# Kernel tuning notes

Measured on AMD Instinct MI355X. Metric: run time of the kernel, lower is better.

## Reference

```python
"""Hybrid decoder trunk: short gated convolution layer(s) followed by differential-attention layer(s) that all read one shared K/V computed from the stream after the last short-conv layer.

Inputs:
  x          (BATCH, SEQ, D_MODEL) float32 residual stream
  positions  (BATCH, SEQ) int32 token positions (used by partial rotary)
  plus all learned parameters (see setup_inputs).
Output: (BATCH, SEQ, D_MODEL).

Each layer is post-norm with DeepNorm residual scaling:
  x <- LN(alpha * x + mixer(x));  x <- LN(alpha * x + conv_ffn(x)).
"""
import math
import jax, jax.numpy as jnp
from jax import lax

D_MODEL = 2048
BATCH = 4
SEQ = 4096
DEPTH = 2

N_A_LAYERS = DEPTH // 2
N_B_LAYERS = DEPTH - N_A_LAYERS
CONV_WIDTH = 3
D_FF = ((8 * D_MODEL // 3 + 255) // 256) * 256
DIFF_HEADS = D_MODEL // 256
DIFF_HEAD_DIM = D_MODEL // DIFF_HEADS // 2
V_HEAD_DIM = 2 * DIFF_HEAD_DIM
QK_WIDTH = DIFF_HEADS * 2 * DIFF_HEAD_DIM
V_WIDTH = DIFF_HEADS * V_HEAD_DIM
ROT_DIM = DIFF_HEAD_DIM // 4
ROPE_THETA = 500000.0
Q_BLOCK = 128
DEEPNORM_ALPHA = (2.0 * DEPTH) ** 0.25
DEEPNORM_BETA = (8.0 * DEPTH) ** -0.25
LN_EPS = 1e-5
SUBLN_EPS = 1e-5


def causal_dwconv(x, w):
    s = x.shape[1]
    xp = jnp.pad(x, ((0, 0), (CONV_WIDTH - 1, 0), (0, 0)))
    y = xp[:, 0:s] * w[0]
    for j in range(1, CONV_WIDTH):
        y = y + xp[:, j:j + s] * w[j]
    return y


def layer_norm(x, g, b):
    xf = x.astype(jnp.float32)
    mu = jnp.mean(xf, axis=-1, keepdims=True)
    var = jnp.mean(jnp.square(xf - mu), axis=-1, keepdims=True)
    y = (xf - mu) * lax.rsqrt(var + LN_EPS)
    return (y * g.astype(jnp.float32) + b.astype(jnp.float32)).astype(x.dtype)


def rms_norm(x, g):
    xf = x.astype(jnp.float32)
    y = xf * lax.rsqrt(jnp.mean(jnp.square(xf), axis=-1, keepdims=True) + SUBLN_EPS)
    return (y * g.astype(jnp.float32)).astype(x.dtype)


def rope_tables(positions):
    inv_freq = ROPE_THETA ** (-jnp.arange(0, ROT_DIM, 2, dtype=jnp.float32) / ROT_DIM)
    ang = positions.astype(jnp.float32)[..., None] * inv_freq
    return jnp.cos(ang), jnp.sin(ang)


def partial_rope(t, cos, sin):
    half = ROT_DIM // 2
    rot = t[..., :ROT_DIM].astype(jnp.float32)
    x1, x2 = rot[..., :half], rot[..., half:]
    c = cos[:, :, None, None, :]
    s = sin[:, :, None, None, :]
    rotated = jnp.concatenate([x1 * c - x2 * s, x2 * c + x1 * s], axis=-1).astype(t.dtype)
    return jnp.concatenate([rotated, t[..., ROT_DIM:]], axis=-1)


def short_conv_mixer(x, w_in, conv_w, w_out):
    b_gate, c_gate, xv = jnp.split(x @ w_in, 3, axis=-1)
    y = b_gate * causal_dwconv(c_gate * xv, conv_w)
    return y @ w_out


def conv_ffn(x, w_up, conv_w, conv_b, w_down):
    h = causal_dwconv(x @ w_up, conv_w) + conv_b
    g, u = jnp.split(h, 2, axis=-1)
    return (jax.nn.silu(g) * u) @ w_down


def shared_kv(x, w_k, w_v, cos, sin):
    bsz, s, _ = x.shape
    k = partial_rope((x @ w_k).reshape(bsz, s, DIFF_HEADS, 2, DIFF_HEAD_DIM), cos, sin)
    v = (x @ w_v).reshape(bsz, s, DIFF_HEADS, V_HEAD_DIM)
    return k, v


def diff_attention(x, k, v, cos, sin, w_q, lam, subln_g, w_o, lambda_init):
    bsz, s, _ = x.shape
    q = (x @ w_q).reshape(bsz, s, DIFF_HEADS, 2, DIFF_HEAD_DIM)
    q = partial_rope(q, cos, sin) * (DIFF_HEAD_DIM ** -0.5)
    lamf = lam.astype(jnp.float32)
    lam_full = (jnp.exp(jnp.sum(lamf[0] * lamf[1])) - jnp.exp(jnp.sum(lamf[2] * lamf[3]))
                + lambda_init)
    kpos = jnp.arange(s)
    neg = jnp.finfo(jnp.float32).min

    def block(i):
        start = i * Q_BLOCK
        qb = lax.dynamic_slice_in_dim(q, start, Q_BLOCK, axis=1)
        sc = jnp.einsum('bqhcd,bkhcd->bhcqk', qb, k).astype(jnp.float32)
        qpos = start + jnp.arange(Q_BLOCK)
        mask = kpos[None, :] <= qpos[:, None]
        p = jax.nn.softmax(jnp.where(mask, sc, neg), axis=-1)
        a = p[:, :, 0] - lam_full * p[:, :, 1]
        return jnp.einsum('bhqk,bkhe->bqhe', a.astype(v.dtype), v)

    o = lax.map(block, jnp.arange(s // Q_BLOCK))
    o = jnp.moveaxis(o, 0, 1).reshape(bsz, s, DIFF_HEADS, V_HEAD_DIM)
    o = rms_norm(o, subln_g) * (1.0 - lambda_init)
    return o.reshape(bsz, s, V_WIDTH) @ w_o


def setup_inputs(seed: int = 0) -> dict:
    key = jax.random.key(seed)
    ks = jax.random.split(key, 16)
    f32 = jnp.float32
    nrm = lambda k, shape: jax.random.normal(k, shape, dtype=f32)
    x = nrm(ks[0], (BATCH, SEQ, D_MODEL))
    positions = jnp.broadcast_to(jnp.arange(SEQ, dtype=jnp.int32), (BATCH, SEQ))
    ln_g = 1.0 + 0.02 * nrm(ks[1], (DEPTH, 2, D_MODEL))
    ln_b = 0.02 * nrm(ks[2], (DEPTH, 2, D_MODEL))
    a_w_in = nrm(ks[3], (N_A_LAYERS, D_MODEL, 3 * D_MODEL)) * D_MODEL ** -0.5
    a_conv_w = nrm(ks[4], (N_A_LAYERS, CONV_WIDTH, D_MODEL)) * CONV_WIDTH ** -0.5
    a_w_out = nrm(ks[5], (N_A_LAYERS, D_MODEL, D_MODEL)) * (D_MODEL ** -0.5 * DEEPNORM_BETA)
    kv_w_k = nrm(ks[6], (D_MODEL, QK_WIDTH)) * D_MODEL ** -0.5
    kv_w_v = nrm(ks[7], (D_MODEL, V_WIDTH)) * (D_MODEL ** -0.5 * DEEPNORM_BETA)
    b_w_q = nrm(ks[8], (N_B_LAYERS, D_MODEL, QK_WIDTH)) * D_MODEL ** -0.5
    b_lambda = 0.1 * nrm(ks[9], (N_B_LAYERS, 4, DIFF_HEAD_DIM))
    b_subln_g = 1.0 + 0.02 * nrm(ks[10], (N_B_LAYERS, V_HEAD_DIM))
    b_w_o = nrm(ks[11], (N_B_LAYERS, V_WIDTH, D_MODEL)) * (V_WIDTH ** -0.5 * DEEPNORM_BETA)
    ffn_w_up = nrm(ks[12], (DEPTH, D_MODEL, 2 * D_FF)) * D_MODEL ** -0.5
    ffn_conv_w = nrm(ks[13], (DEPTH, CONV_WIDTH, 2 * D_FF)) * CONV_WIDTH ** -0.5
    ffn_conv_b = 0.02 * nrm(ks[14], (DEPTH, 2 * D_FF))
    ffn_w_down = nrm(ks[15], (DEPTH, D_FF, D_MODEL)) * (D_FF ** -0.5 * DEEPNORM_BETA)
    return {'x': x, 'positions': positions, 'ln_g': ln_g, 'ln_b': ln_b,
            'a_w_in': a_w_in, 'a_conv_w': a_conv_w, 'a_w_out': a_w_out,
            'kv_w_k': kv_w_k, 'kv_w_v': kv_w_v,
            'b_w_q': b_w_q, 'b_lambda': b_lambda, 'b_subln_g': b_subln_g, 'b_w_o': b_w_o,
            'ffn_w_up': ffn_w_up, 'ffn_conv_w': ffn_conv_w, 'ffn_conv_b': ffn_conv_b,
            'ffn_w_down': ffn_w_down}


def reference(x, positions, ln_g, ln_b, a_w_in, a_conv_w, a_w_out, kv_w_k, kv_w_v,
              b_w_q, b_lambda, b_subln_g, b_w_o, ffn_w_up, ffn_conv_w, ffn_conv_b,
              ffn_w_down):
    cos, sin = rope_tables(positions)
    k_sh, v_sh = None, None
    for layer in range(DEPTH):
        if layer < N_A_LAYERS:
            mix = short_conv_mixer(x, a_w_in[layer], a_conv_w[layer], a_w_out[layer])
        else:
            j = layer - N_A_LAYERS
            if j == 0:
                k_sh, v_sh = shared_kv(x, kv_w_k, kv_w_v, cos, sin)
            lambda_init = 0.8 - 0.6 * math.exp(-0.3 * layer)
            mix = diff_attention(x, k_sh, v_sh, cos, sin, b_w_q[j], b_lambda[j],
                                 b_subln_g[j], b_w_o[j], lambda_init)
        x = layer_norm(DEEPNORM_ALPHA * x + mix, ln_g[layer, 0], ln_b[layer, 0])
        ffn = conv_ffn(x, ffn_w_up[layer], ffn_conv_w[layer], ffn_conv_b[layer], ffn_w_down[layer])
        x = layer_norm(DEEPNORM_ALPHA * x + ffn, ln_g[layer, 1], ln_b[layer, 1])
    return x
```

## Files before the change

kernel.hip:

```cpp
#include <hip/hip_runtime.h>
#include <hip/hip_bf16.h>
#include <hip/hip_cooperative_groups.h>
#include <cstdio>
#include <cstdint>
namespace cg = cooperative_groups;

extern __shared__ __attribute__((aligned(16))) unsigned char g_lds[];
constexpr int WTAB_OFF = 131072 + 16;
__device__ __forceinline__ int olane() { int l; asm volatile("v_mbcnt_lo_u32_b32 %0, -1, 0\n\tv_mbcnt_hi_u32_b32 %0, -1, %0" : "=v"(l)); return l; }
template <int M> __device__ __forceinline__ float swz_xor(float v, int lane) { return __builtin_bit_cast(float, __builtin_amdgcn_ds_bpermute((lane ^ M) << 2, __builtin_bit_cast(int, v))); }
template <int M> __device__ __forceinline__ float xadd(float v, int lane) { return v + swz_xor<M>(v, lane); }
__device__ __forceinline__ float wsum64(float v, int lane) { v = xadd<1>(v, lane); v = xadd<2>(v, lane); v = xadd<4>(v, lane); v = xadd<8>(v, lane); v = xadd<16>(v, lane); return xadd<32>(v, lane); }
__device__ __forceinline__ unsigned hwslot() { return (unsigned)__builtin_amdgcn_s_getreg((5 << 11) | 4) & 63u; }
__device__ __forceinline__ int otid() {
    const int wid = __builtin_amdgcn_readfirstlane(((volatile __attribute__((address_space(3))) int*)(g_lds + WTAB_OFF))[hwslot()]);
    return wid * 64 + olane();
}
#ifndef PG8_ALIGN
#define PG8_ALIGN true
#endif
#ifndef PG8_SP2
#define PG8_SP2 true
#endif
namespace pg8 {
#define PG8_LAS __attribute__((address_space(3)))
typedef unsigned short bf16_t;
typedef short bf16x8 __attribute__((ext_vector_type(8)));
typedef float f32x4 __attribute__((ext_vector_type(4)));
typedef unsigned u32x4 __attribute__((ext_vector_type(4)));
constexpr int BM = 256, BK = 64, HALF = 128, HTB = HALF * BK * 2  , STAGE_BYTES = 8 * HTB, NXCD = 8, WGM = 8;

__host__ __device__ __forceinline__ int lds_byte(int r, int c) { const int st = (r >> 4) * 2 + (c >> 5), rr = r & 15, cc = c & 31, ob = rr * 64 + cc * 2; return st * 1024 + (ob ^ (((ob >> 9) & 1) << 5)); }
__host__ __device__ __forceinline__ void stage_rc(int b, int& R, int& C) { const int st = b / 1024, sb = b % 1024, swz = sb ^ (((sb >> 9) & 1) << 5); R = (st >> 1) * 16 + swz / 64; C = (st & 1) * 32 + (swz % 64) / 2; }
__host__ __device__ __forceinline__ int perm32(int rho) { const int n = rho >> 4, i = rho & 15; return 8 * (i >> 2) + 4 * n + (i & 3); }

struct Unit { int pm, pn; };
struct Gemm { const bf16_t* A; const bf16_t* Bt; int M, N, K; };

struct StaticOrder {
    int nM, nN, nwg, G, c;
    __host__ __device__ void init(int M, int N, int G_, int c_) { nM = M / BM; nN = N / BM; nwg = nM * nN; G = G_; c = c_; }
    __host__ __device__ bool next(int i, Unit& u) const {
        const long L = (long)i * G + c; if (L >= nwg) return false;
        int wgid = (int)L; { const int q = nwg / NXCD, r = nwg % NXCD, xcd = wgid % NXCD, off = wgid / NXCD; wgid = (xcd < r ? xcd * (q + 1) : r * (q + 1) + (xcd - r) * q) + off; }
        const int nig = WGM * nN, gid = wgid / nig, fm = gid * WGM, gsz = (nM - fm) < WGM ? (nM - fm) : WGM;
        u.pm = fm + ((wgid % nig) % gsz); u.pn = (wgid % nig) / gsz; return true;
    }
    __device__ __forceinline__ void a_ready(const Unit&) const {}
    __device__ __forceinline__ void done(const Unit&) const {}
};
__device__ __forceinline__ unsigned cvt_pk_bf16(float lo, float hi) { unsigned r; asm volatile("v_cvt_pk_bf16_f32 %0, %1, %2" : "=v"(r) : "v"(lo), "v"(hi)); return r; }
typedef unsigned u32x2 __attribute__((ext_vector_type(2)));
typedef float f32x2 __attribute__((ext_vector_type(2)));
struct EpiBf16P {
    static constexpr bool PERM = true, AFTER_DRAIN = false;
    bf16_t* O; int ldc;
    const float* rcos; const float* rsin;
    static __device__ __forceinline__ float pull(int addr, float v) { return __builtin_bit_cast(float, __builtin_amdgcn_ds_bpermute(addr, __builtin_bit_cast(int, v))); }
    __device__ __forceinline__ void operator()(const f32x4 (&acc)[2][2][4][2], const Unit& u, int wr, int wc, int fr, int fq) const {
        const int row0 = u.pm * BM + wr * 64 + fr, col0 = u.pn * BM + wc * 32 + 8 * fq;
        const bool rope = rcos != nullptr && wc == 0 && u.pn < 16;
// ... 68 lines not shown
                f32x4 gv, bv; if (sp) { gv = *(const gf4*)(gp + cc); bv = *(const gf4*)(bbp + cc); }
                f32x4 bs[2][4];
#pragma unroll
                for (int ai = 0; ai < 2; ++ai)
#pragma unroll
                    for (int m = 0; m < 4; ++m) bs[ai][m] = *(const gf4*)(bp + (unsigned)((row0 + ai * HALF + m * 16) * ldc + cc));
#pragma unroll
                for (int ai = 0; ai < 2; ++ai)
#pragma unroll
                    for (int m = 0; m < 4; ++m) { f32x4 x = bs[ai][m];
                        if (sp) x = (x - st[ai][m].x) * st[ai][m].y * gv + bv;
                        *(gf4*)(op + (unsigned)((row0 + ai * HALF + m * 16) * ldc + cc)) = x * alpha + acc[ai][bj][m][n]; }
                asm volatile("" ::: "memory"); }
    }
};
struct EpiMix {
    static constexpr bool PERM = true, AFTER_DRAIN = false;
    const bf16_t* CV; bf16_t* Y; const float* cw;
    static __device__ __forceinline__ void up8(const u32x4 w, f32x4& lo, f32x4& hi) {
        lo = (f32x4){__uint_as_float(w.x << 16), __uint_as_float(w.x & 0xffff0000u), __uint_as_float(w.y << 16), __uint_as_float(w.y & 0xffff0000u)};
        hi = (f32x4){__uint_as_float(w.z << 16), __uint_as_float(w.z & 0xffff0000u), __uint_as_float(w.w << 16), __uint_as_float(w.w & 0xffff0000u)}; }
    __device__ __forceinline__ void operator()(const f32x4 (&acc)[2][2][4][2], const Unit& u, int wr, int wc, int fr, int fq) const {
        typedef u32x4 __attribute__((address_space(1))) gu4; typedef f32x4 __attribute__((address_space(1))) gf4;
        const bf16_t __attribute__((address_space(1)))* const cvp = (const bf16_t __attribute__((address_space(1)))*)CV;
        bf16_t __attribute__((address_space(1)))* const yp = (bf16_t __attribute__((address_space(1)))*)Y;
        const float __attribute__((address_space(1)))* const wp = (const float __attribute__((address_space(1)))*)cw;
        const int row0 = u.pm * BM + wr * 64 + fr;
#pragma unroll
        for (int bj = 0; bj < 2; ++bj) {
            const int ch = u.pn * BM + bj * HALF + wc * 32 + 8 * fq;
            const f32x4 w0a = *(const gf4*)(wp + ch), w0b = *(const gf4*)(wp + ch + 4), w1a = *(const gf4*)(wp + 2048 + ch), w1b = *(const gf4*)(wp + 2048 + ch + 4),
                        w2a = *(const gf4*)(wp + 4096 + ch), w2b = *(const gf4*)(wp + 4096 + ch + 4);
#pragma unroll
            for (int ai = 0; ai < 2; ++ai) {
                u32x4 c0[4], c1[4], c2[4];
#pragma unroll
                for (int m = 0; m < 4; ++m) { const int t = row0 + ai * HALF + m * 16; const unsigned off = (unsigned)(t * 2048 + ch);
                    c0[m] = *(const gu4*)(cvp + off);
                    c1[m] = (t & 4095) >= 1 ? *(const gu4*)(cvp + off - 2048) : (u32x4){0u, 0u, 0u, 0u};
                    c2[m] = (t & 4095) >= 2 ? *(const gu4*)(cvp + off - 4096) : (u32x4){0u, 0u, 0u, 0u}; }
#pragma unroll
                for (int m = 0; m < 4; ++m) { const int t = row0 + ai * HALF + m * 16;
                    f32x4 a0, b0, a1, b1, a2, b2; up8(c0[m], a0, b0); up8(c1[m], a1, b1); up8(c2[m], a2, b2);
                    const f32x4 ya = acc[ai][bj][m][0] * (w0a * a2 + w1a * a1 + w2a * a0), yb = acc[ai][bj][m][1] * (w0b * b2 + w1b * b1 + w2b * b0);
                    u32x4 w; w.x = cvt_pk_bf16(ya[0], ya[1]); w.y = cvt_pk_bf16(ya[2], ya[3]); w.z = cvt_pk_bf16(yb[0], yb[1]); w.w = cvt_pk_bf16(yb[2], yb[3]);
                    *(gu4*)(yp + (unsigned)(t * 2048 + ch)) = w; }
            }
        }
    }
};
template <int CTRL> __device__ __forceinline__ float dpp_ror(float v) { return __builtin_bit_cast(float, __builtin_amdgcn_update_dpp(0, __builtin_bit_cast(int, v), CTRL, 0xF, 0xF, false)); }
struct EpiConvGate {
    static constexpr bool PERM = true, AFTER_DRAIN = false;
    bf16_t* ACT; bf16_t* HALO; const float* cw; const float* cb;
    __device__ __forceinline__ void operator()(const f32x4 (&acc)[2][2][4][2], const Unit& u, int wr, int wc, int fr, int fq) const {
        constexpr int FF_ = 5632, N2 = 2 * FF_;
        typedef f32x4 __attribute__((address_space(1))) gf4; typedef u32x2 __attribute__((address_space(1))) gu2;
        const float __attribute__((address_space(1)))* const cwp = (const float __attribute__((address_space(1)))*)cw;
        const float __attribute__((address_space(1)))* const cbp = (const float __attribute__((address_space(1)))*)cb;
        bf16_t __attribute__((address_space(1)))* const actp = (bf16_t __attribute__((address_space(1)))*)ACT;
        bf16_t __attribute__((address_space(1)))* const halop = (bf16_t __attribute__((address_space(1)))*)HALO;
        const int chl = wc * 32 + 8 * fq;
        f32x4 wgv[2][3], wuv[2][3], bgv[2], buv[2];
#pragma unroll
        for (int n = 0; n < 2; ++n) { const unsigned ch = (unsigned)(u.pn * 128 + chl + 4 * n);
#pragma unroll
            for (int q = 0; q < 3; ++q) { wgv[n][q] = *(const gf4*)(cwp + q * N2 + ch); wuv[n][q] = *(const gf4*)(cwp + q * N2 + FF_ + ch); }
            bgv[n] = *(const gf4*)(cbp + ch); buv[n] = *(const gf4*)(cbp + FF_ + ch); }
#pragma unroll
        for (int n = 0; n < 2; ++n) {
            const int ch = u.pn * 128 + chl + 4 * n;
            const f32x4 wg0 = wgv[n][0], wg1 = wgv[n][1], wg2 = wgv[n][2], bg = bgv[n], wu0 = wuv[n][0], wu1 = wuv[n][1], wu2 = wuv[n][2], bu = buv[n];
#pragma unroll
            for (int ai = 0; ai < 2; ++ai) {
                const int rb = u.pm * BM + ai * HALF + wr * 64;
                f32x4 pg1 = {0.f, 0.f, 0.f, 0.f}, pg2 = pg1, pu1 = pg1, pu2 = pg1;
#pragma unroll
                for (int m = 0; m < 4; ++m) {
                    const f32x4 g = acc[ai][0][m][n], uu = acc[ai][1][m][n];
                    f32x4 rg1, rg2, ru1, ru2;
#pragma unroll
                    for (int j = 0; j < 4; ++j) { rg1[j] = dpp_ror<0x121>(g[j]); rg2[j] = dpp_ror<0x122>(g[j]); ru1[j] = dpp_ror<0x121>(uu[j]); ru2[j] = dpp_ror<0x122>(uu[j]); }
                    const f32x4 hg1 = fr >= 1 ? rg1 : pg1, hg2 = fr >= 2 ? rg2 : pg2, hu1 = fr >= 1 ? ru1 : pu1, hu2 = fr >= 2 ? ru2 : pu2;
                    const f32x4 gc = wg0 * hg2 + wg1 * hg1 + wg2 * g + bg, uc = wu0 * hu2 + wu1 * hu1 + wu2 * uu + bu;
                    f32x4 a;
#pragma unroll
                    for (int j = 0; j < 4; ++j) a[j] = gc[j] * __builtin_amdgcn_rcpf(1.0f + __builtin_amdgcn_exp2f(-1.4426950408889634f * gc[j])) * uc[j];
                    if (m > 0 || fr >= 2) { u32x2 w; w.x = cvt_pk_bf16(a[0], a[1]); w.y = cvt_pk_bf16(a[2], a[3]);
                        *(gu2*)(actp + (unsigned)((rb + m * 16 + fr) * FF_ + ch)) = w; }
                    if (m == 0 && fr < 2) { bf16_t __attribute__((address_space(1)))* hp = halop + (unsigned)(((rb >> 6) * 4 + 2 + fr) * N2 + u.pn * 256 + chl + 4 * n);
                        u32x2 hg, hu; hg.x = cvt_pk_bf16(g[0], g[1]); hg.y = cvt_pk_bf16(g[2], g[3]); hu.x = cvt_pk_bf16(uu[0], uu[1]); hu.y = cvt_pk_bf16(uu[2], uu[3]); *(gu2*)hp = hg; *(gu2*)(hp + 128) = hu; }
                    if (m == 3 && fr >= 14) { bf16_t __attribute__((address_space(1)))* hp = halop + (unsigned)(((rb >> 6) * 4 + (fr - 14)) * N2 + u.pn * 256 + chl + 4 * n);
                        u32x2 hg, hu; hg.x = cvt_pk_bf16(g[0], g[1]); hg.y = cvt_pk_bf16(g[2], g[3]); hu.x = cvt_pk_bf16(uu[0], uu[1]); hu.y = cvt_pk_bf16(uu[2], uu[3]); *(gu2*)hp = hg; *(gu2*)(hp + 128) = hu; }
                    pg1 = rg1; pg2 = rg2; pu1 = ru1; pu2 = ru2;
                }
            }
        }
    }
};
template <class Epi, class Sched, bool ALIGN_EPI = false, bool SP2 = false>
__device__ __forceinline__ void gemm_phase(PG8_LAS unsigned char* lds, const Gemm g, const Sched& S, const Epi& E) {
    const int tid = otid(), wid = __builtin_amdgcn_readfirstlane(tid >> 6), lane = tid & 63, wr = wid >> 2, wc = wid & 3, fr = lane & 15, fq = lane >> 4;
    const int K = g.K, nt = K / BK;
    unsigned voffA[2], voffB[2];
#pragma unroll
    for (int i = 0; i < 2; ++i) { int R, C; stage_rc(tid * 16 + i * 8192, R, C); const int Rb = Epi::PERM ? ((R & ~31) + perm32(R & 31)) : R;
        voffA[i] = (unsigned)(R * K + C) * 2u; voffB[i] = (unsigned)(Rb * K + C) * 2u; }
    const size_t kstep = (size_t)(BK * 2);
    const size_t hstep = (size_t)HALF * K * 2;
    const size_t tstep = 2 * hstep;
    const unsigned ldsw = (unsigned)wid * 1024u;
    const int aoff = lds_byte(wr * 64 + fr, fq * 8), boff = lds_byte(wc * 32 + fr, fq * 8);
#define PG8_SA(b, h) (((b) * 2 + (h)) * HTB)
#define PG8_SB(b, h) ((4 + (b) * 2 + (h)) * HTB)
#define PG8_STAGE(bufoff, gbase, voff) do { _Pragma("unroll") for (int _i = 0; _i < 2; ++_i) \
        __builtin_amdgcn_global_load_lds((const unsigned*)((const char*)(gbase) + (voff)[_i]), (PG8_LAS unsigned*)(lds + (bufoff) + ldsw + _i * 8192), 16, 0, 0); } while (0)
#define PG8_LDA(dst, b, h) do { _Pragma("unroll") for (int m = 0; m < 4; ++m) _Pragma("unroll") for (int k = 0; k < 2; ++k) dst[m][k] = *(const PG8_LAS bf16x8*)(lds + PG8_SA(b, h) + aoff + m * 2048 + k * 1024); } while (0)
#define PG8_LDB(dst, b, h) do { _Pragma("unroll") for (int n = 0; n < 2; ++n) _Pragma("unroll") for (int k = 0; k < 2; ++k) dst[n][k] = *(const PG8_LAS bf16x8*)(lds + PG8_SB(b, h) + boff + n * 2048 + k * 1024); } while (0)
#define PG8_MMA(ai, bj, At, Bt) do { __builtin_amdgcn_s_setprio(1); _Pragma("unroll") for (int m = 0; m < 4; ++m) _Pragma("unroll") for (int n = 0; n < 2; ++n) _Pragma("unroll") for (int k = 0; k < 2; ++k) \
        acc[ai][bj][m][n] = __builtin_amdgcn_mfma_f32_16x16x32_bf16(Bt[n][k], At[m][k], acc[ai][bj][m][n], 0, 0, 0); __builtin_amdgcn_s_setprio(0); } while (0)
#define PG8_WAIT_V(n) asm volatile("s_waitcnt vmcnt(" #n ")" ::: "memory")
#define PG8_WAIT_L(n) asm volatile("s_waitcnt lgkmcnt(" #n ")" ::: "memory")
#define PG8_BAR __builtin_amdgcn_s_barrier()
#define PG8_SCHED __builtin_amdgcn_sched_barrier(0)
    Unit cur, nxt; int ui = 0;
    if (!S.next(0, cur)) return;
    f32x4 acc[2][2][4][2];
#pragma unroll
    for (int a = 0; a < 2; ++a)
#pragma unroll
        for (int b = 0; b < 2; ++b)
#pragma unroll
            for (int m = 0; m < 4; ++m)
#pragma unroll
                for (int n = 0; n < 2; ++n) acc[a][b][m][n] = (f32x4){0.f, 0.f, 0.f, 0.f};
    bf16x8 At[4][2], B0[2][2], B1[2][2];
    const char* cA = (const char*)g.A + (size_t)cur.pm * tstep; const char* cB = (const char*)g.Bt + (size_t)cur.pn * tstep;
    S.a_ready(cur);
    if constexpr (SP2) {
        PG8_STAGE(PG8_SB(0, 0), cB, voffB); PG8_STAGE(PG8_SB(0, 1), cB + hstep, voffB); PG8_STAGE(PG8_SA(0, 0), cA, voffA); PG8_STAGE(PG8_SA(0, 1), cA + hstep, voffA);
        if (wr == 1) PG8_BAR;
        PG8_WAIT_V(2); PG8_BAR;
        PG8_STAGE(PG8_SB(1, 0), cB + kstep, voffB); PG8_STAGE(PG8_SA(1, 0), cA + kstep, voffA); PG8_STAGE(PG8_SB(1, 1), cB + hstep + kstep, voffB);
        PG8_WAIT_V(6); PG8_BAR;
    } else {
        PG8_STAGE(PG8_SB(0, 0), cB, voffB); PG8_STAGE(PG8_SA(0, 0), cA, voffA); PG8_STAGE(PG8_SB(0, 1), cB + hstep, voffB); PG8_STAGE(PG8_SA(0, 1), cA + hstep, voffA);
// ... 261 lines not shown
#pragma unroll
        for (int e = 8; e < 16; ++e) S.tq[e] = *(const f32x4*)QROW(e); SBAR(); }
#undef QROW
    pv_tile<0, SK>(o, vb0, pa0, pa1, pa2, pa3, ACT(even ? NT - 2 : NT - 1));
    if (even) { MASKT(pB0, pB1, NT - 1); partialSM(pB0, pB1, m_reg, mnB, alB); __syncthreads(); RESC(alB);
        finishSM(pB0, pB1, alB, l_reg, pa0, pa1, pa2, pa3); SBAR(); pv_tile<1, SK>(o, vb0, pa0, pa1, pa2, pa3, ACT(NT - 1)); }
    SBAR(); SEAM_K0();
    if (hi == 0) li_l[r32] = l_reg; asm volatile("s_waitcnt lgkmcnt(0)" ::: "memory");
    float rli[16];
#pragma unroll
    for (int r = 0; r < 16; ++r) rli[r] = __builtin_amdgcn_rcpf(li_l[crow(r, hi)]);
    TOut* Ow = cur.O + (size_t)(wid * QBLK) * LDO;
#pragma unroll
    for (int r = 0; r < 16; ++r) { const int orow = crow(r, hi);
#pragma unroll
        for (int d0 = 0; d0 < 4; ++d0) { const float v = o[d0][r] * rli[r];
            if constexpr (same_t<TOut, float>::v) { Ow[(size_t)orow * LDO + d0 * 32 + r32] = v; }
            else { const float vn = swz_xor<1>(v, lane);
                   if ((r32 & 1) == 0) *(unsigned*)(Ow + (size_t)orow * LDO + d0 * 32 + r32) = cvtpk(v, vn); } } }
    if constexpr (F32) {
#pragma unroll
        for (int d0 = 0; d0 < 8; ++d0) S.qr[d0] = pack8(S.tq[2 * d0], S.tq[2 * d0 + 1]); }
    __syncthreads();
#undef RESC
#undef KBASE
#undef ACT
#undef MASKT
#undef SEAM_K0
#undef HALF_STEP
}
#undef ROW
#undef VMW
#undef VMWN
#undef SLOAD_H
#undef SWRITE_HK
#undef SWRITE_HV
#undef SWRITE_H
#undef SLOAD_F
#undef SWRITE_KF
#undef SWRITE_VF

}

typedef unsigned short bf16_t;
typedef float f32x4 __attribute__((ext_vector_type(4)));
typedef unsigned u32x4 __attribute__((ext_vector_type(4)));
typedef unsigned u32x2 __attribute__((ext_vector_type(2)));
#define LAS __attribute__((address_space(3)))

constexpr int T_ = 16384, DM = 2048, FF = 5632, SEQ = 4096, N6 = 6144, NUP = 2 * FF;
constexpr float ALPHA = 1.4142135623730951f;
constexpr float LN_EPS = 1e-5f, SUBLN_EPS = 1e-5f;
constexpr float LAMBDA_INIT = 0.35550906759309685f;
constexpr int NTHREADS = 512, LDS_STAGE = 131072, LDS_BYTES = LDS_STAGE + 16 + 256;

constexpr size_t SZ_WIN = (size_t)N6 * DM * 2, SZ_WSQ = (size_t)DM * DM * 2, SZ_WUP = (size_t)NUP * DM * 2, SZ_WDN = (size_t)DM * FF * 2;
constexpr size_t OFF_WIN = 0, OFF_WOUT = OFF_WIN + SZ_WIN, OFF_WUP0 = OFF_WOUT + SZ_WSQ, OFF_WDN0 = OFF_WUP0 + SZ_WUP;
constexpr size_t OFF_WQKV = OFF_WDN0 + SZ_WDN, OFF_WO = OFF_WQKV + SZ_WIN, OFF_WUP1 = OFF_WO + SZ_WSQ, OFF_WDN1 = OFF_WUP1 + SZ_WUP;
constexpr size_t OFF_Z = OFF_WDN1 + SZ_WDN, OFF_XB = OFF_Z + (size_t)T_ * DM * 4, OFF_R = OFF_XB + (size_t)T_ * DM * 2;
constexpr size_t SZ_R = (size_t)T_ * 8192 * 2, OFF_ROPE = OFF_R + SZ_R, OFF_BAR = OFF_ROPE + (size_t)T_ * 16 * 4 * 2, OFF_LNST = OFF_BAR + 16384, WS_END = OFF_LNST + 3 * (size_t)T_ * 2 * 4;
#define LNST(i) ((float*)(ws + OFF_LNST) + (size_t)(i) * 2 * T_)
constexpr size_t R_BIG = 0, R_SMALL = (size_t)T_ * N6 * 2;
constexpr size_t R_ACT = 0, R_HALO = (size_t)T_ * FF * 2;
static_assert(R_HALO + (size_t)(T_ / 64) * 4 * NUP * 4 <= SZ_R, "halo fits");

struct Params {
    const float* x; const int* pos; const float* ln_g; const float* ln_b; const float* a_w_in; const float* a_conv_w; const float* a_w_out;
    const float* w_k; const float* w_v; const float* w_q; const float* lam; const float* subln_g; const float* w_o;
    const float* w_up; const float* ffn_cw; const float* ffn_cb; const float* w_dn;
    float* out; unsigned char* ws;
};

__device__ __forceinline__ unsigned pk2(float lo, float hi) { return pg8::cvt_pk_bf16(lo, hi); }
__device__ __forceinline__ float bf_lo(unsigned w) { return __uint_as_float(w << 16); }
__device__ __forceinline__ float bf_hi(unsigned w) { return __uint_as_float(w & 0xffff0000u); }
__device__ __forceinline__ float wave_sum(float v, int lane) {
    return wsum64(v, lane);
}
#define LDS_WAIT() asm volatile("s_waitcnt lgkmcnt(0)" ::: "memory")

struct TItem { const float* W; bf16_t* WT; int K, N, mode, row_off, item; };
__device__ __forceinline__ void titem_load(const TItem& t, int lane, f32x4 (&v)[8]) {
    const int nblk = t.N / 32, kb = t.item / nblk, nb = t.item - kb * nblk, k0 = 64 * kb, n0 = 32 * nb, c4 = (lane & 7) * 4;
#pragma unroll
    for (int i = 0; i < 8; ++i) v[i] = *(const f32x4*)(t.W + (size_t)(k0 + 8 * i + (lane >> 3)) * t.N + n0 + c4);
}
__device__ __forceinline__ void titem_store(const TItem& t, int lane, const f32x4 (&v)[8], LAS float* scr) {
    const int K = t.K, nblk = t.N / 32, kb = t.item / nblk, nb = t.item - kb * nblk, k0 = 64 * kb, n0 = 32 * nb, c4 = (lane & 7) * 4;
#pragma unroll
    for (int i = 0; i < 8; ++i) { const int kk = 8 * i + (lane >> 3);
        scr[kk * 33 + c4 + 0] = v[i][0]; scr[kk * 33 + c4 + 1] = v[i][1]; scr[kk * 33 + c4 + 2] = v[i][2]; scr[kk * 33 + c4 + 3] = v[i][3]; }
    LDS_WAIT();
    int drow0;
    if (t.mode == 0) drow0 = t.row_off + n0;
    else if (t.mode == 1) { const int isu = n0 >= FF, c = isu ? n0 - FF : n0; drow0 = (c >> 7) * 256 + (isu ? 128 : 0) + (c & 127); }
    else { if (n0 < DM) drow0 = 2 * DM + n0;
           else { const int isv = n0 >= 2 * DM, c = n0 - (isv ? 2 * DM : DM); drow0 = (c >> 7) * 256 + (isv ? 128 : 0) + (c & 127); } }
    const int c = lane & 7;
#pragma unroll
    for (int j = 0; j < 4; ++j) { const int n = (lane >> 3) + 8 * j; const LAS float* s = scr + (8 * c) * 33 + n;
        u32x4 o; o.x = pk2(s[0 * 33], s[1 * 33]); o.y = pk2(s[2 * 33], s[3 * 33]); o.z = pk2(s[4 * 33], s[5 * 33]); o.w = pk2(s[6 * 33], s[7 * 33]);
        *(u32x4*)(t.WT + (size_t)(drow0 + n) * K + k0 + 8 * c) = o; }
    LDS_WAIT();
}
__device__ __forceinline__ TItem titem_decode(const Params& p, unsigned char* ws, int it) {
    constexpr int I_IN = (DM / 64) * (N6 / 32), I_SQ = (DM / 64) * (DM / 32), I_UP = (DM / 64) * (NUP / 32), I_DN = (FF / 64) * (DM / 32);
    int r = it;
// ... 68 lines not shown
        for (int r = 0; r < 16; ++r) {
            const size_t ro = (size_t)(t0 + r) * DM + ch;
            float b[8], cvv[8], y[8];
            unpack8(*(const u32x4*)(Bq + ro), b); unpack8(*(const u32x4*)(CV + ro), cvv);
#pragma unroll
            for (int k = 0; k < 8; ++k) { const float cv = cvv[k]; y[k] = b[k] * (w0[k] * m2[k] + w1[k] * m1[k] + w2[k] * cv); m2[k] = m1[k]; m1[k] = cv; }
            u32x4 o; o.x = pk2(y[0], y[1]); o.y = pk2(y[2], y[3]); o.z = pk2(y[4], y[5]); o.w = pk2(y[6], y[7]);
            *(u32x4*)(Y + (size_t)(t0 + r) * DM + ch) = o;
        }
    }
}

__device__ __forceinline__ void phase_ln(const float* Z, float* OUT, bf16_t* XB, const float* g, const float* b, float* ST) {
    constexpr int RPI = 4;
    const int lane = otid() & 63, gw = blockIdx.x * 8 + (otid() >> 6), NGW = gridDim.x * 8;
    for (int row0 = gw * RPI; row0 < T_; row0 += NGW * RPI) {
        f32x4 v[RPI][8]; float s[RPI], s2[RPI];
#pragma unroll
        for (int r = 0; r < RPI; ++r) { const f32x4* zr = (const f32x4*)(Z + (size_t)(row0 + r) * DM) + lane;
#pragma unroll
            for (int j = 0; j < 8; ++j) v[r][j] = zr[64 * j]; }
#pragma unroll
        for (int r = 0; r < RPI; ++r) { s[r] = 0.f;
#pragma unroll
            for (int j = 0; j < 8; ++j) s[r] += (v[r][j][0] + v[r][j][1]) + (v[r][j][2] + v[r][j][3]); }
#pragma unroll
        for (int r = 0; r < RPI; ++r) s[r] = wsum64(s[r], lane);
#pragma unroll
        for (int r = 0; r < RPI; ++r) { const float mean = s[r] * (1.f / DM); s[r] = mean; s2[r] = 0.f;
#pragma unroll
            for (int j = 0; j < 8; ++j) { v[r][j] = v[r][j] - mean; s2[r] += (v[r][j][0] * v[r][j][0] + v[r][j][1] * v[r][j][1]) + (v[r][j][2] * v[r][j][2] + v[r][j][3] * v[r][j][3]); } }
#pragma unroll
        for (int r = 0; r < RPI; ++r) s2[r] = wsum64(s2[r], lane);
        if (ST && lane == 0) {
#pragma unroll
            for (int r = 0; r < RPI; ++r) { ST[2 * (size_t)(row0 + r)] = s[r]; ST[2 * (size_t)(row0 + r) + 1] = 1.f / sqrtf(s2[r] * (1.f / DM) + LN_EPS); } }
#pragma unroll
        for (int j = 0; j < 8; ++j) { const f32x4 gg = ((const f32x4*)g)[lane + 64 * j], bb = ((const f32x4*)b)[lane + 64 * j];
#pragma unroll
            for (int r = 0; r < RPI; ++r) { const float rstd = 1.f / sqrtf(s2[r] * (1.f / DM) + LN_EPS);
                const f32x4 o = v[r][j] * rstd * gg + bb;
                if (OUT) ((f32x4*)(OUT + (size_t)(row0 + r) * DM) + lane)[64 * j] = o;
                if (XB) { u32x2 w; w.x = pk2(o[0], o[1]); w.y = pk2(o[2], o[3]); ((u32x2*)(XB + (size_t)(row0 + r) * DM) + lane)[64 * j] = w; } } }
    }
}

__device__ __forceinline__ f32x4 silu_mul(f32x4 gc, f32x4 uc) {
    f32x4 a;
#pragma unroll
    for (int j = 0; j < 4; ++j) a[j] = gc[j] * __builtin_amdgcn_rcpf(1.0f + __builtin_amdgcn_exp2f(-1.4426950408889634f * gc[j])) * uc[j];
    return a;
}
__device__ __forceinline__ void phase_fixup(const Params& p, const float* cw, const float* cb) {
    bf16_t* ACT = (bf16_t*)(p.ws + OFF_R + R_ACT); const bf16_t* HALO = (const bf16_t*)(p.ws + OFF_R + R_HALO);
    const int gt = blockIdx.x * NTHREADS + otid(), NGT = gridDim.x * NTHREADS;
    constexpr int NG = FF / 4;
    for (int id = gt; id < (T_ / 64) * NG; id += NGT) {
        const int blk = id / NG, ch = (id - blk * NG) * 4, cpg = (ch >> 7) * 256 + (ch & 127);
        const f32x4 z = {0.f, 0.f, 0.f, 0.f};
        const bool prev = (blk & 63) != 0;
        const bf16_t* hp = HALO + (size_t)(blk - 1) * 4 * NUP + cpg; const bf16_t* hc = HALO + (size_t)blk * 4 * NUP + cpg;
#define HL(ptr) ([](const bf16_t* q_) { const u32x2 w_ = *(const u32x2*)q_; return (f32x4){bf_lo(w_.x), bf_hi(w_.x), bf_lo(w_.y), bf_hi(w_.y)}; }(ptr))
        const f32x4 g_m2 = prev ? HL(hp) : z, g_m1 = prev ? HL(hp + NUP) : z, g_0 = HL(hc + 2 * NUP), g_1 = HL(hc + 3 * NUP);
        const f32x4 u_m2 = prev ? HL(hp + 128) : z, u_m1 = prev ? HL(hp + NUP + 128) : z, u_0 = HL(hc + 2 * NUP + 128), u_1 = HL(hc + 3 * NUP + 128);
        const f32x4 wg0 = *(const f32x4*)(cw + ch), wg1 = *(const f32x4*)(cw + NUP + ch), wg2 = *(const f32x4*)(cw + 2 * NUP + ch), bg = *(const f32x4*)(cb + ch);
        const f32x4 wu0 = *(const f32x4*)(cw + FF + ch), wu1 = *(const f32x4*)(cw + NUP + FF + ch), wu2 = *(const f32x4*)(cw + 2 * NUP + FF + ch), bu = *(const f32x4*)(cb + FF + ch);
        const f32x4 a0 = silu_mul(wg0 * g_m2 + wg1 * g_m1 + wg2 * g_0 + bg, wu0 * u_m2 + wu1 * u_m1 + wu2 * u_0 + bu);
        const f32x4 a1 = silu_mul(wg0 * g_m1 + wg1 * g_0 + wg2 * g_1 + bg, wu0 * u_m1 + wu1 * u_0 + wu2 * u_1 + bu);
        u32x2 w; w.x = pk2(a0[0], a0[1]); w.y = pk2(a0[2], a0[3]); *(u32x2*)(ACT + (size_t)(blk * 64) * FF + ch) = w;
        w.x = pk2(a1[0], a1[1]); w.y = pk2(a1[2], a1[3]); *(u32x2*)(ACT + (size_t)(blk * 64 + 1) * FF + ch) = w;
    }
}

__device__ __forceinline__ void phase_rope(const Params& p) {
    bf16_t* QKV = (bf16_t*)(p.ws + OFF_R + R_BIG); const float* COS = (const float*)(p.ws + OFF_ROPE); const float* SIN = COS + T_ * 16;
    const int gt = blockIdx.x * NTHREADS + otid(), NGT = gridDim.x * NTHREADS;
    for (int id = gt; id < T_ * 32; id += NGT) {
        const int t = id >> 5, grp = id & 31;
        bf16_t* base = QKV + (size_t)t * N6 + grp * 128;
        float x1[16], x2[16], c[16], s[16];
        { float tmp[8]; unpack8(*(const u32x4*)(base), tmp);
#pragma unroll
          for (int k = 0; k < 8; ++k) x1[k] = tmp[k];
          unpack8(*(const u32x4*)(base + 8), tmp);
#pragma unroll
          for (int k = 0; k < 8; ++k) x1[8 + k] = tmp[k];
          unpack8(*(const u32x4*)(base + 16), tmp);
#pragma unroll
          for (int k = 0; k < 8; ++k) x2[k] = tmp[k];
          unpack8(*(const u32x4*)(base + 24), tmp);
#pragma unroll
          for (int k = 0; k < 8; ++k) x2[8 + k] = tmp[k]; }
#pragma unroll
        for (int q = 0; q < 4; ++q) { const f32x4 cc = *(const f32x4*)(COS + t * 16 + 4 * q), ss = *(const f32x4*)(SIN + t * 16 + 4 * q);
#pragma unroll
            for (int k = 0; k < 4; ++k) { c[4 * q + k] = cc[k]; s[4 * q + k] = ss[k]; } }
        float n1[16], n2[16];
#pragma unroll
        for (int k = 0; k < 16; ++k) { n1[k] = x1[k] * c[k] - x2[k] * s[k]; n2[k] = x2[k] * c[k] + x1[k] * s[k]; }
        u32x4 o;
        o.x = pk2(n1[0], n1[1]); o.y = pk2(n1[2], n1[3]); o.z = pk2(n1[4], n1[5]); o.w = pk2(n1[6], n1[7]); *(u32x4*)(base) = o;
        o.x = pk2(n1[8], n1[9]); o.y = pk2(n1[10], n1[11]); o.z = pk2(n1[12], n1[13]); o.w = pk2(n1[14], n1[15]); *(u32x4*)(base + 8) = o;
        o.x = pk2(n2[0], n2[1]); o.y = pk2(n2[2], n2[3]); o.z = pk2(n2[4], n2[5]); o.w = pk2(n2[6], n2[7]); *(u32x4*)(base + 16) = o;
        o.x = pk2(n2[8], n2[9]); o.y = pk2(n2[10], n2[11]); o.z = pk2(n2[12], n2[13]); o.w = pk2(n2[14], n2[15]); *(u32x4*)(base + 24) = o;
    }
}

typedef att::BlockRef<att::bf16, att::bf16> ABlock;
__device__ __forceinline__ ABlock attn_ref(const att::bf16* QKV, att::bf16* AO0, att::bf16* AO1, int L, int pass) {
    const int i = L >> 8, wl = L & 255, bh = i * 8 + (wl & 7), sub = wl >> 3, c = sub >> 4, e = (sub >> 3) & 1, x = sub & 7;
    const int b = bh >> 3, h = bh & 7, qb = pass ? 15 - x : x;
    ABlock r;
    const size_t row0 = (size_t)b * SEQ;
    r.Q = QKV + (row0 + (size_t)qb * 256) * N6 + h * 256 + c * 128;
    r.K = QKV + row0 * N6 + DM + h * 256 + c * 128;
    r.V = QKV + row0 * N6 + 2 * DM + h * 256 + e * 128;
    r.O = (c ? AO1 : AO0) + (row0 + (size_t)qb * 256) * DM + h * 256 + e * 128;
// ... 98 lines not shown
    if (otid() == 0) {
        unsigned* bar = b.bar;
        __builtin_amdgcn_s_waitcnt(0);
        unsigned nloc = b.st[0], nx = b.st[1];
        if (nloc == 0u) { xcd_barrier_complete(bar, b.x, nloc, nx); b.st[0] = nloc; b.st[1] = nx; }
        const unsigned old = xb_add(&bar[XB_XSUB(b.x)], 1u);
        const unsigned gen = old / nloc;
        if (old + 1u == (gen + 1u) * nloc) {
            __builtin_amdgcn_fence(__ATOMIC_RELEASE, "agent");
            asm volatile("s_waitcnt vmcnt(0)" ::: "memory");
            const unsigned og = xb_add(&bar[XB_TOP], 1u);
            const unsigned tg = og / nx;
            if (og + 1u == (tg + 1u) * nx) xb_add(&bar[XB_TOPGEN], 1u);
            else XB_SPIN(xb_ld(&bar[XB_TOPGEN]) == tg, bar);
            __builtin_amdgcn_fence(__ATOMIC_ACQUIRE, "agent");
            xb_add(&bar[XB_XGEN(b.x)], 1u);
            asm volatile("s_waitcnt vmcnt(0)" ::: "memory");
        } else {
            XB_SPIN(xb_ld(&bar[XB_XGEN(b.x)]) == gen, bar);
            __builtin_amdgcn_fence(__ATOMIC_ACQUIRE, "agent");
            asm volatile("s_waitcnt vmcnt(0)" ::: "memory");
        }
    }
    __syncthreads();
}

template <int layer>
__device__ __forceinline__ void layer_body(const Params& p, LAS unsigned char* ldsl, unsigned char* lds, const XcdBarrier& bar, const int G, const int c) {
        unsigned char* ws = p.ws; float* Z = (float*)(ws + OFF_Z); bf16_t* XB = (bf16_t*)(ws + OFF_XB);
        if constexpr (layer == 0) {
            { pg8::Gemm g{XB, (const bf16_t*)(ws + OFF_WIN), T_, 2 * DM, DM}; pg8::StaticOrder S; S.init(T_, 2 * DM, G, c);
              pg8::EpiGateCV E{(bf16_t*)(ws + OFF_R + R_BIG), (bf16_t*)(ws + OFF_R + R_BIG) + (size_t)T_ * DM};
              pg8::gemm_phase<pg8::EpiGateCV, pg8::StaticOrder, PG8_ALIGN, PG8_SP2>(ldsl, g, S, E); }
            xcd_barrier(bar);
            { pg8::Gemm g{XB, (const bf16_t*)(ws + OFF_WIN) + (size_t)2 * DM * DM, T_, DM, DM}; pg8::StaticOrder S; S.init(T_, DM, G, c);
              pg8::EpiMix E{(const bf16_t*)(ws + OFF_R + R_BIG) + (size_t)T_ * DM, (bf16_t*)(ws + OFF_R + R_SMALL), p.a_conv_w};
              pg8::gemm_phase<pg8::EpiMix, pg8::StaticOrder, PG8_ALIGN, PG8_SP2>(ldsl, g, S, E); }
            xcd_barrier(bar);
        } else {
            { pg8::Gemm g{XB, (const bf16_t*)(ws + OFF_WQKV), T_, N6, DM}; pg8::StaticOrder S; S.init(T_, N6, G, c);
              pg8::EpiBf16P E{(bf16_t*)(ws + OFF_R + R_BIG), N6, (const float*)(ws + OFF_ROPE), (const float*)(ws + OFF_ROPE) + T_ * 16};
              pg8::gemm_phase<pg8::EpiBf16P, pg8::StaticOrder, PG8_ALIGN, PG8_SP2>(ldsl, g, S, E); }
            xcd_barrier(bar);
            phase_attn(p, (char*)lds); xcd_barrier(bar); phase_combine(p); xcd_barrier(bar);
        }
        { pg8::Gemm g{(const bf16_t*)(ws + OFF_R + R_SMALL), (const bf16_t*)(ws + (layer ? OFF_WO : OFF_WOUT)), T_, DM, DM}; pg8::StaticOrder S; S.init(T_, DM, G, c);
          pg8::EpiResF32 E{layer ? (const float*)Z : p.x, Z, DM, ALPHA, layer ? (const float*)LNST(1) : nullptr, p.ln_g + DM, p.ln_b + DM};
          pg8::gemm_phase<pg8::EpiResF32, pg8::StaticOrder, PG8_ALIGN, PG8_SP2>(ldsl, g, S, E); }
        xcd_barrier(bar);
        phase_ln(Z, nullptr, XB, p.ln_g + (size_t)(layer * 2) * DM, p.ln_b + (size_t)(layer * 2) * DM, LNST(layer * 2));
        xcd_barrier(bar);
        const float* cw = p.ffn_cw + (size_t)layer * 3 * NUP; const float* cb = p.ffn_cb + (size_t)layer * NUP;
        { pg8::Gemm g{XB, (const bf16_t*)(ws + (layer ? OFF_WUP1 : OFF_WUP0)), T_, NUP, DM}; pg8::StaticOrder S; S.init(T_, NUP, G, c);
          pg8::EpiConvGate E{(bf16_t*)(ws + OFF_R + R_ACT), (bf16_t*)(ws + OFF_R + R_HALO), cw, cb};
          pg8::gemm_phase<pg8::EpiConvGate, pg8::StaticOrder, PG8_ALIGN, PG8_SP2>(ldsl, g, S, E); }
        xcd_barrier(bar);
        phase_fixup(p, cw, cb);
        xcd_barrier(bar);
        { pg8::Gemm g{(const bf16_t*)(ws + OFF_R + R_ACT), (const bf16_t*)(ws + (layer ? OFF_WDN1 : OFF_WDN0)), T_, DM, FF}; pg8::StaticOrder S; S.init(T_, DM, G, c);
          pg8::EpiResF32 E{Z, Z, DM, ALPHA, LNST(layer * 2), p.ln_g + (size_t)(layer * 2) * DM, p.ln_b + (size_t)(layer * 2) * DM};
          pg8::gemm_phase<pg8::EpiResF32, pg8::StaticOrder, PG8_ALIGN, PG8_SP2>(ldsl, g, S, E); }
        xcd_barrier(bar);
        phase_ln(Z, layer ? p.out : nullptr, layer ? nullptr : XB, p.ln_g + (size_t)(layer * 2 + 1) * DM, p.ln_b + (size_t)(layer * 2 + 1) * DM, layer ? nullptr : LNST(1));
        if (layer == 0) xcd_barrier(bar);
    }

__global__ void __launch_bounds__(NTHREADS, 2) fwd_megakernel(Params p) {
    extern __shared__ __attribute__((aligned(16))) unsigned char lds[];
    cg::grid_group grid = cg::this_grid();
    LAS unsigned char* ldsl = (LAS unsigned char*)lds;
    unsigned char* ws = p.ws;
    float* Z = (float*)(ws + OFF_Z); bf16_t* XB = (bf16_t*)(ws + OFF_XB);
    const int G = gridDim.x, c = blockIdx.x;

    volatile LAS unsigned* st = (volatile LAS unsigned*)(ldsl + LDS_STAGE);
    { const int t0 = threadIdx.x; if ((t0 & 63) == 0) ((volatile LAS int*)(ldsl + WTAB_OFF))[hwslot()] = t0 >> 6; if (t0 < 4) st[t0] = 0u; }
    __syncthreads();
    const XcdBarrier bar = xcd_barrier_post((unsigned*)(ws + OFF_BAR), st);
    phase_prologue(p, ldsl);
    if (gridDim.x == 0x7fffffffu) grid.sync();
    xcd_barrier(bar);
    layer_body<0>(p, ldsl, lds, bar, G, c);
    layer_body<1>(p, ldsl, lds, bar, G, c);
}

extern "C" void kernel_launch(void* const* d_in, const int* in_sizes, int n_in, void* d_out, int out_size, void* d_ws, size_t ws_size, hipStream_t stream) {
    static int grid = 0;
    if (grid == 0) {
        if (n_in != 17 || in_sizes[0] != T_ * DM || out_size != T_ * DM || ws_size < WS_END) {
            fprintf(stderr, "kernel_launch: unexpected shapes (n_in %d, in0 %d, out %d, ws %zu, need %zu)\n", n_in, n_in > 0 ? in_sizes[0] : -1, out_size, ws_size, (size_t)WS_END); grid = -1; return; }
        int dev = 0, cus = 0, per_cu = 0;
        (void)hipGetDevice(&dev); (void)hipDeviceGetAttribute(&cus, hipDeviceAttributeMultiprocessorCount, dev);
        if (hipFuncSetAttribute((const void*)fwd_megakernel, hipFuncAttributeMaxDynamicSharedMemorySize, LDS_BYTES) != hipSuccess) { fprintf(stderr, "kernel_launch: hipFuncSetAttribute failed\n"); grid = -1; return; }
        if (hipOccupancyMaxActiveBlocksPerMultiprocessor(&per_cu, (const void*)fwd_megakernel, NTHREADS, LDS_BYTES) != hipSuccess || per_cu < 1) { fprintf(stderr, "kernel_launch: occupancy query says %d\n", per_cu); per_cu = 1; }
        (void)hipGetLastError();
        if (cus <= 0) cus = 256;
        grid = cus;
    }
    if (grid < 0) return;
    Params p{};
    p.x = (const float*)d_in[0]; p.pos = (const int*)d_in[1]; p.ln_g = (const float*)d_in[2]; p.ln_b = (const float*)d_in[3];
    p.a_w_in = (const float*)d_in[4]; p.a_conv_w = (const float*)d_in[5]; p.a_w_out = (const float*)d_in[6];
    p.w_k = (const float*)d_in[7]; p.w_v = (const float*)d_in[8]; p.w_q = (const float*)d_in[9]; p.lam = (const float*)d_in[10];
    p.subln_g = (const float*)d_in[11]; p.w_o = (const float*)d_in[12]; p.w_up = (const float*)d_in[13]; p.ffn_cw = (const float*)d_in[14];
    p.ffn_cb = (const float*)d_in[15]; p.w_dn = (const float*)d_in[16];
    p.out = (float*)d_out; p.ws = (unsigned char*)d_ws;
    (void)hipMemsetAsync((unsigned char*)d_ws + OFF_BAR, 0, XCD_BAR_WORDS * 4, stream);
// ... 5 lines not shown
```

Baseline: 4.176 ms.

## Resolve conv-gate halos within workgroup via LDS and store fp32 boundary halos

The fused conv-gate epilogue now passes the last two rows of each 64-row wave tile to the next wave tile through an LDS table after a workgroup barrier. Only the tile-boundary rows (the first rows of the workgroup's 256-row block) still need the global halo and fixup pass. That fixup pass now iterates over 256-row tiles instead of 64-row blocks, so it does about a quarter of the previous work. Halo values are stored in fp32 rather than bf16, which is more exact but doubles halo bytes; the cost is an extra LDS region and a barrier inside the epilogue.

```diff
diff --git a/kernel.hip b/kernel.hip
--- a/kernel.hip
+++ b/kernel.hip
@@ -6,7 +6,7 @@
 namespace cg = cooperative_groups;
 
 extern __shared__ __attribute__((aligned(16))) unsigned char g_lds[];
-constexpr int WTAB_OFF = 131072 + 16;
+constexpr int WTAB_OFF = 131072 + 16, HTAB_OFF = 131072 + 16 + 256;
 __device__ __forceinline__ int olane() { int l; asm volatile("v_mbcnt_lo_u32_b32 %0, -1, 0\n\tv_mbcnt_hi_u32_b32 %0, -1, %0" : "=v"(l)); return l; }
 template <int M> __device__ __forceinline__ float swz_xor(float v, int lane) { return __builtin_bit_cast(float, __builtin_amdgcn_ds_bpermute((lane ^ M) << 2, __builtin_bit_cast(int, v))); }
 template <int M> __device__ __forceinline__ float xadd(float v, int lane) { return v + swz_xor<M>(v, lane); }
@@ -181,29 +181,38 @@
 template <int CTRL> __device__ __forceinline__ float dpp_ror(float v) { return __builtin_bit_cast(float, __builtin_amdgcn_update_dpp(0, __builtin_bit_cast(int, v), CTRL, 0xF, 0xF, false)); }
 struct EpiConvGate {
     static constexpr bool PERM = true, AFTER_DRAIN = false;
-    bf16_t* ACT; bf16_t* HALO; const float* cw; const float* cb;
+    bf16_t* ACT; float* HALO; const float* cw; const float* cb;
     __device__ __forceinline__ void operator()(const f32x4 (&acc)[2][2][4][2], const Unit& u, int wr, int wc, int fr, int fq) const {
         constexpr int FF_ = 5632, N2 = 2 * FF_;
         typedef f32x4 __attribute__((address_space(1))) gf4; typedef u32x2 __attribute__((address_space(1))) gu2;
         const float __attribute__((address_space(1)))* const cwp = (const float __attribute__((address_space(1)))*)cw;
         const float __attribute__((address_space(1)))* const cbp = (const float __attribute__((address_space(1)))*)cb;
         bf16_t __attribute__((address_space(1)))* const actp = (bf16_t __attribute__((address_space(1)))*)ACT;
-        bf16_t __attribute__((address_space(1)))* const halop = (bf16_t __attribute__((address_space(1)))*)HALO;
+        float __attribute__((address_space(1)))* const halop = (float __attribute__((address_space(1)))*)HALO;
         const int chl = wc * 32 + 8 * fq;
-        f32x4 wgv[2][3], wuv[2][3], bgv[2], buv[2];
-#pragma unroll
-        for (int n = 0; n < 2; ++n) { const unsigned ch = (unsigned)(u.pn * 128 + chl + 4 * n);
-#pragma unroll
-            for (int q = 0; q < 3; ++q) { wgv[n][q] = *(const gf4*)(cwp + q * N2 + ch); wuv[n][q] = *(const gf4*)(cwp + q * N2 + FF_ + ch); }
-            bgv[n] = *(const gf4*)(cbp + ch); buv[n] = *(const gf4*)(cbp + FF_ + ch); }
+        PG8_LAS float* const tab = (PG8_LAS float*)(g_lds + HTAB_OFF);
+        if (fr >= 14) {
+#pragma unroll
+            for (int ai = 0; ai < 2; ++ai)
+#pragma unroll
+                for (int bj = 0; bj < 2; ++bj)
+#pragma unroll
+                    for (int n = 0; n < 2; ++n) *(PG8_LAS f32x4*)(tab + ((2 * ai + wr) * 2 + (fr - 14)) * 256 + bj * 128 + chl + 4 * n) = acc[ai][bj][3][n];
+        }
+        asm volatile("s_waitcnt lgkmcnt(0)" ::: "memory"); __builtin_amdgcn_s_barrier(); asm volatile("" ::: "memory");
 #pragma unroll
         for (int n = 0; n < 2; ++n) {
             const int ch = u.pn * 128 + chl + 4 * n;
-            const f32x4 wg0 = wgv[n][0], wg1 = wgv[n][1], wg2 = wgv[n][2], bg = bgv[n], wu0 = wuv[n][0], wu1 = wuv[n][1], wu2 = wuv[n][2], bu = buv[n];
+            const f32x4 wg0 = *(const gf4*)(cwp + ch), wg1 = *(const gf4*)(cwp + N2 + ch), wg2 = *(const gf4*)(cwp + 2 * N2 + ch), bg = *(const gf4*)(cbp + ch);
+            const f32x4 wu0 = *(const gf4*)(cwp + FF_ + ch), wu1 = *(const gf4*)(cwp + N2 + FF_ + ch), wu2 = *(const gf4*)(cwp + 2 * N2 + FF_ + ch), bu = *(const gf4*)(cbp + FF_ + ch);
 #pragma unroll
             for (int ai = 0; ai < 2; ++ai) {
                 const int rb = u.pm * BM + ai * HALF + wr * 64;
+                const bool hasprev = (ai == 1) || (wr == 1);
                 f32x4 pg1 = {0.f, 0.f, 0.f, 0.f}, pg2 = pg1, pu1 = pg1, pu2 = pg1;
+                if (hasprev) { const PG8_LAS float* pr = tab + ((2 * ai + wr - 1) * 2) * 256 + chl + 4 * n;
+                    const f32x4 g62 = *(const PG8_LAS f32x4*)(pr), g63 = *(const PG8_LAS f32x4*)(pr + 256), u62 = *(const PG8_LAS f32x4*)(pr + 128), u63 = *(const PG8_LAS f32x4*)(pr + 256 + 128);
+                    pg1 = g63; pu1 = u63; pg2 = fr == 0 ? g62 : g63; pu2 = fr == 0 ? u62 : u63; }
 #pragma unroll
                 for (int m = 0; m < 4; ++m) {
                     const f32x4 g = acc[ai][0][m][n], uu = acc[ai][1][m][n];
@@ -215,12 +224,12 @@
                     f32x4 a;
 #pragma unroll
                     for (int j = 0; j < 4; ++j) a[j] = gc[j] * __builtin_amdgcn_rcpf(1.0f + __builtin_amdgcn_exp2f(-1.4426950408889634f * gc[j])) * uc[j];
-                    if (m > 0 || fr >= 2) { u32x2 w; w.x = cvt_pk_bf16(a[0], a[1]); w.y = cvt_pk_bf16(a[2], a[3]);
+                    if (m > 0 || fr >= 2 || hasprev) { u32x2 w; w.x = cvt_pk_bf16(a[0], a[1]); w.y = cvt_pk_bf16(a[2], a[3]);
                         *(gu2*)(actp + (unsigned)((rb + m * 16 + fr) * FF_ + ch)) = w; }
-                    if (m == 0 && fr < 2) { bf16_t __attribute__((address_space(1)))* hp = halop + (unsigned)(((rb >> 6) * 4 + 2 + fr) * N2 + u.pn * 256 + chl + 4 * n);
-                        u32x2 hg, hu; hg.x = cvt_pk_bf16(g[0], g[1]); hg.y = cvt_pk_bf16(g[2], g[3]); hu.x = cvt_pk_bf16(uu[0], uu[1]); hu.y = cvt_pk_bf16(uu[2], uu[3]); *(gu2*)hp = hg; *(gu2*)(hp + 128) = hu; }
-                    if (m == 3 && fr >= 14) { bf16_t __attribute__((address_space(1)))* hp = halop + (unsigned)(((rb >> 6) * 4 + (fr - 14)) * N2 + u.pn * 256 + chl + 4 * n);
-                        u32x2 hg, hu; hg.x = cvt_pk_bf16(g[0], g[1]); hg.y = cvt_pk_bf16(g[2], g[3]); hu.x = cvt_pk_bf16(uu[0], uu[1]); hu.y = cvt_pk_bf16(uu[2], uu[3]); *(gu2*)hp = hg; *(gu2*)(hp + 128) = hu; }
+                    if (m == 0 && fr < 2 && !hasprev) { float __attribute__((address_space(1)))* hp = halop + (unsigned)(((rb >> 6) * 4 + 2 + fr) * N2 + u.pn * 256 + chl + 4 * n);
+                        *(gf4*)hp = g; *(gf4*)(hp + 128) = uu; }
+                    if (m == 3 && fr >= 14 && ai == 1 && wr == 1) { float __attribute__((address_space(1)))* hp = halop + (unsigned)(((rb >> 6) * 4 + (fr - 14)) * N2 + u.pn * 256 + chl + 4 * n);
+                        *(gf4*)hp = g; *(gf4*)(hp + 128) = uu; }
                     pg1 = rg1; pg2 = rg2; pu1 = ru1; pu2 = ru2;
                 }
             }
@@ -588,7 +597,7 @@
 constexpr float ALPHA = 1.4142135623730951f;
 constexpr float LN_EPS = 1e-5f, SUBLN_EPS = 1e-5f;
 constexpr float LAMBDA_INIT = 0.35550906759309685f;
-constexpr int NTHREADS = 512, LDS_STAGE = 131072, LDS_BYTES = LDS_STAGE + 16 + 256;
+constexpr int NTHREADS = 512, LDS_STAGE = 131072, LDS_BYTES = LDS_STAGE + 16 + 256 + 8192;
 
 constexpr size_t SZ_WIN = (size_t)N6 * DM * 2, SZ_WSQ = (size_t)DM * DM * 2, SZ_WUP = (size_t)NUP * DM * 2, SZ_WDN = (size_t)DM * FF * 2;
 constexpr size_t OFF_WIN = 0, OFF_WOUT = OFF_WIN + SZ_WIN, OFF_WUP0 = OFF_WOUT + SZ_WSQ, OFF_WDN0 = OFF_WUP0 + SZ_WUP;
@@ -763,17 +772,16 @@
     return a;
 }
 __device__ __forceinline__ void phase_fixup(const Params& p, const float* cw, const float* cb) {
-    bf16_t* ACT = (bf16_t*)(p.ws + OFF_R + R_ACT); const bf16_t* HALO = (const bf16_t*)(p.ws + OFF_R + R_HALO);
+    bf16_t* ACT = (bf16_t*)(p.ws + OFF_R + R_ACT); const float* HALO = (const float*)(p.ws + OFF_R + R_HALO);
     const int gt = blockIdx.x * NTHREADS + otid(), NGT = gridDim.x * NTHREADS;
     constexpr int NG = FF / 4;
-    for (int id = gt; id < (T_ / 64) * NG; id += NGT) {
-        const int blk = id / NG, ch = (id - blk * NG) * 4, cpg = (ch >> 7) * 256 + (ch & 127);
+    for (int id = gt; id < (T_ / 256) * NG; id += NGT) {
+        const int tile = id / NG, blk = 4 * tile, ch = (id - tile * NG) * 4, cpg = (ch >> 7) * 256 + (ch & 127);
         const f32x4 z = {0.f, 0.f, 0.f, 0.f};
         const bool prev = (blk & 63) != 0;
-        const bf16_t* hp = HALO + (size_t)(blk - 1) * 4 * NUP + cpg; const bf16_t* hc = HALO + (size_t)blk * 4 * NUP + cpg;
-#define HL(ptr) ([](const bf16_t* q_) { const u32x2 w_ = *(const u32x2*)q_; return (f32x4){bf_lo(w_.x), bf_hi(w_.x), bf_lo(w_.y), bf_hi(w_.y)}; }(ptr))
-        const f32x4 g_m2 = prev ? HL(hp) : z, g_m1 = prev ? HL(hp + NUP) : z, g_0 = HL(hc + 2 * NUP), g_1 = HL(hc + 3 * NUP);
-        const f32x4 u_m2 = prev ? HL(hp + 128) : z, u_m1 = prev ? HL(hp + NUP + 128) : z, u_0 = HL(hc + 2 * NUP + 128), u_1 = HL(hc + 3 * NUP + 128);
+        const float* hp = HALO + (size_t)(blk - 1) * 4 * NUP + cpg; const float* hc = HALO + (size_t)blk * 4 * NUP + cpg;
+        const f32x4 g_m2 = prev ? *(const f32x4*)(hp) : z, g_m1 = prev ? *(const f32x4*)(hp + NUP) : z, g_0 = *(const f32x4*)(hc + 2 * NUP), g_1 = *(const f32x4*)(hc + 3 * NUP);
+        const f32x4 u_m2 = prev ? *(const f32x4*)(hp + 128) : z, u_m1 = prev ? *(const f32x4*)(hp + NUP + 128) : z, u_0 = *(const f32x4*)(hc + 2 * NUP + 128), u_1 = *(const f32x4*)(hc + 3 * NUP + 128);
         const f32x4 wg0 = *(const f32x4*)(cw + ch), wg1 = *(const f32x4*)(cw + NUP + ch), wg2 = *(const f32x4*)(cw + 2 * NUP + ch), bg = *(const f32x4*)(cb + ch);
         const f32x4 wu0 = *(const f32x4*)(cw + FF + ch), wu1 = *(const f32x4*)(cw + NUP + FF + ch), wu2 = *(const f32x4*)(cw + 2 * NUP + FF + ch), bu = *(const f32x4*)(cb + FF + ch);
         const f32x4 a0 = silu_mul(wg0 * g_m2 + wg1 * g_m1 + wg2 * g_0 + bg, wu0 * u_m2 + wu1 * u_m1 + wu2 * u_0 + bu);
@@ -978,7 +986,7 @@
         xcd_barrier(bar);
         const float* cw = p.ffn_cw + (size_t)layer * 3 * NUP; const float* cb = p.ffn_cb + (size_t)layer * NUP;
         { pg8::Gemm g{XB, (const bf16_t*)(ws + (layer ? OFF_WUP1 : OFF_WUP0)), T_, NUP, DM}; pg8::StaticOrder S; S.init(T_, NUP, G, c);
-          pg8::EpiConvGate E{(bf16_t*)(ws + OFF_R + R_ACT), (bf16_t*)(ws + OFF_R + R_HALO), cw, cb};
+          pg8::EpiConvGate E{(bf16_t*)(ws + OFF_R + R_ACT), (float*)(ws + OFF_R + R_HALO), cw, cb};
           pg8::gemm_phase<pg8::EpiConvGate, pg8::StaticOrder, PG8_ALIGN, PG8_SP2>(ldsl, g, S, E); }
         xcd_barrier(bar);
         phase_fixup(p, cw, cb);
```

Result: no change. 4.157 ms (median of 3 runs) (-0.4%).
